# Kernel optimization log

Measured on AMD Instinct MI355X. Metric: run time of the kernel, lower is better.

## Reference

```python
"""Hybrid bidirectional encoder trunk: DEPTH layers, each with
  (1) adaLN-modulated pre-RMSNorm -> ONE combined input projection whose columns are split into three
      parallel head groups (Hymba style):
        A: 2-D neighbourhood attention on the 64-wide token grid (QK-norm, 2-D relative position bias),
        B: multi-head latent attention (low-rank q / kv, decoupled shared rotary key, QK-norm),
        C: gated short convolution y = B * conv3(C * x_in) (centred depthwise width-3),
      per-head output RMSNorm, concatenation over head groups, ONE output projection, adaLN-gated residual;
  (2) adaLN-modulated pre-RMSNorm -> SwiGLU FFN -> adaLN-gated residual.
Inputs: x (BATCH, SEQ, D_MODEL) f32, c (BATCH, D_MODEL) f32, positions (BATCH, SEQ) int32,
per-layer parameters stacked on a leading DEPTH axis. Output: (BATCH, SEQ, D_MODEL).
"""
import jax, jax.numpy as jnp
from jax import lax

D_MODEL = 1024
BATCH = 4
SEQ = 8192
DEPTH = 2

GRID_W = 64
HEAD_DIM = 64
NA_HEADS = D_MODEL // 256
NA_WIDTH = NA_HEADS * HEAD_DIM
NA_KR_MAX = 8
NA_KC = 16
MLA_HEADS = D_MODEL // 128
MLA_NOPE = 64
MLA_ROPE = 32
MLA_V = 64
MLA_Q_RANK = 384
MLA_KV_RANK = 256
MLA_WIDTH = MLA_HEADS * MLA_V
ROPE_THETA = 10000.0
Q_BLOCK = 128
CONV_WIDTH = D_MODEL // 4
CONV_K = 3
D_MIX = NA_WIDTH + MLA_WIDTH + CONV_WIDTH
D_IN = 3 * NA_WIDTH + MLA_Q_RANK + MLA_KV_RANK + MLA_ROPE + 3 * CONV_WIDTH
OUT_GROUPS = D_MIX // HEAD_DIM
D_FF = -(-8 * D_MODEL // (3 * 256)) * 256
EPS = 1e-6


def rms_norm(x, g):
    xf = x.astype(jnp.float32)
    y = xf * lax.rsqrt(jnp.mean(xf * xf, axis=-1, keepdims=True) + EPS)
    return (y * g.astype(jnp.float32)).astype(x.dtype)


def ada_norm(x, g, shift, scale):
    return rms_norm(x, g) * (1 + scale) + shift


def rope_tables(positions):
    inv = ROPE_THETA ** (-jnp.arange(0, MLA_ROPE, 2, dtype=jnp.float32) / MLA_ROPE)
    ang = positions.astype(jnp.float32)[..., None] * inv
    return jnp.cos(ang), jnp.sin(ang)


def apply_rope(x, cos, sin):
    xf = x.astype(jnp.float32)
    x1, x2 = jnp.split(xf, 2, axis=-1)
    return jnp.concatenate([x1 * cos - x2 * sin, x2 * cos + x1 * sin], axis=-1).astype(x.dtype)


def neighbourhood_attention(q, k, v, rpb):
    b, t, h, dh = q.shape
    rows = t // GRID_W
    kr = min(NA_KR_MAX, rows)
    kc = NA_KC
    qg = q.reshape(b, rows, GRID_W, h, dh)
    kg = k.reshape(b, rows, GRID_W, h, dh)
    vg = v.reshape(b, rows, GRID_W, h, dh)
    r = jnp.arange(rows)
    row_start = jnp.clip(r - kr // 2, 0, rows - kr)
    row_idx = row_start[:, None] + jnp.arange(kr)[None, :]
    k_band = kg[:, row_idx]
    v_band = vg[:, row_idx]
    s = jnp.einsum('brqhd,brjwhd->bhrqjw', qg, k_band).astype(jnp.float32) * (dh ** -0.5)
    cols = jnp.arange(GRID_W)
    col_start = jnp.clip(cols - kc // 2, 0, GRID_W - kc)
    col_ok = (cols[None, :] >= col_start[:, None]) & (cols[None, :] < col_start[:, None] + kc)
    dr_i = row_idx - r[:, None] + NA_KR_MAX - 1
    dc_i = jnp.clip(cols[None, :] - cols[:, None] + kc - 1, 0, 2 * kc - 2)
    bias = rpb[:, dr_i[:, None, :, None], dc_i[None, :, None, :]]
    s = jnp.where(col_ok[:, None, :], s + bias.astype(jnp.float32)[None], -jnp.inf)
    p = jax.nn.softmax(s.reshape(b, h, rows, GRID_W, kr * GRID_W), axis=-1)
    p = p.reshape(s.shape).astype(v.dtype)
    o = jnp.einsum('bhrqjw,brjwhd->brqhd', p, v_band)
    return o.reshape(b, t, h * dh)


def latent_attention(c_q, c_kv, k_rope, q_a_g, kv_a_g, w_uq, w_ukv, qn_g, kn_g, qr_g, kr_g, cos, sin):
    b, t, _ = c_q.shape
    q = (rms_norm(c_q, q_a_g) @ w_uq).reshape(b, t, MLA_HEADS, MLA_NOPE + MLA_ROPE)
    kv = (rms_norm(c_kv, kv_a_g) @ w_ukv).reshape(b, t, MLA_HEADS, MLA_NOPE + MLA_V)
    q_nope = rms_norm(q[..., :MLA_NOPE], qn_g)
    q_rope = apply_rope(rms_norm(q[..., MLA_NOPE:], qr_g), cos[:, :, None], sin[:, :, None])
    k_nope = rms_norm(kv[..., :MLA_NOPE], kn_g)
    v = kv[..., MLA_NOPE:]
    k_r = apply_rope(rms_norm(k_rope, kr_g), cos, sin)
    scale = (MLA_NOPE + MLA_ROPE) ** -0.5
    nb = t // Q_BLOCK

    def to_blocks(a):
        return jnp.moveaxis(a.reshape(b, nb, Q_BLOCK, *a.shape[2:]), 1, 0)

    def block(qs):
        qn, qr = qs
        s = jnp.einsum('bqhd,bkhd->bhqk', qn, k_nope) + jnp.einsum('bqhr,bkr->bhqk', qr, k_r)
        p = jax.nn.softmax(s.astype(jnp.float32) * scale, axis=-1).astype(v.dtype)
        return jnp.einsum('bhqk,bkhd->bqhd', p, v)

    o = lax.map(block, (to_blocks(q_nope), to_blocks(q_rope)))
    return jnp.moveaxis(o, 0, 1).reshape(b, t, MLA_WIDTH)


def short_conv(x_in, gate_b, gate_c, conv_w, conv_b):
    u = gate_c * x_in
    y = lax.conv_general_dilated(u, conv_w[:, None, :], window_strides=(1,),
                                 padding=((CONV_K // 2, CONV_K // 2),),
                                 dimension_numbers=('NWC', 'WIO', 'NWC'),
                                 feature_group_count=CONV_WIDTH) + conv_b
    return gate_b * y


def setup_inputs(seed: int = 0) -> dict:
    key = jax.random.key(seed)
    ks = jax.random.split(key, 24)
    f32 = jnp.float32

    def dense(k, shape, fan_in, mult=1.0):
        return jax.random.normal(k, shape, f32) * (mult * fan_in ** -0.5)

    def gain(k, shape):
        return 1.0 + 0.05 * jax.random.normal(k, shape, f32)

    def small(k, shape, s):
        return s * jax.random.normal(k, shape, f32)

    L = DEPTH
    return {
        'x': jax.random.normal(ks[0], (BATCH, SEQ, D_MODEL), f32),
        'c': jax.random.normal(ks[1], (BATCH, D_MODEL), f32),
        'positions': jnp.broadcast_to(jnp.arange(SEQ, dtype=jnp.int32), (BATCH, SEQ)),
        'norm1_g': gain(ks[2], (L, D_MODEL)),
        'norm2_g': gain(ks[3], (L, D_MODEL)),
        'w_ada': dense(ks[4], (L, D_MODEL, 6 * D_MODEL), D_MODEL, 0.5),
        'b_ada': small(ks[5], (L, 6 * D_MODEL), 0.02),
        'w_in': dense(ks[6], (L, D_MODEL, D_IN), D_MODEL),
        'na_q_g': gain(ks[7], (L, HEAD_DIM)),
        'na_k_g': gain(ks[8], (L, HEAD_DIM)),
        'na_rpb': small(ks[9], (L, NA_HEADS, 2 * NA_KR_MAX - 1, 2 * NA_KC - 1), 0.05),
        'mla_q_a_g': gain(ks[10], (L, MLA_Q_RANK)),
        'mla_kv_a_g': gain(ks[11], (L, MLA_KV_RANK)),
        'mla_w_uq': dense(ks[12], (L, MLA_Q_RANK, MLA_HEADS * (MLA_NOPE + MLA_ROPE)), MLA_Q_RANK),
        'mla_w_ukv': dense(ks[13], (L, MLA_KV_RANK, MLA_HEADS * (MLA_NOPE + MLA_V)), MLA_KV_RANK),
        'mla_qn_g': gain(ks[14], (L, MLA_NOPE)),
        'mla_kn_g': gain(ks[15], (L, MLA_NOPE)),
        'mla_qr_g': gain(ks[16], (L, MLA_ROPE)),
        'mla_kr_g': gain(ks[17], (L, MLA_ROPE)),
        'conv_w': dense(ks[18], (L, CONV_K, CONV_WIDTH), CONV_K),
        'conv_b': small(ks[19], (L, CONV_WIDTH), 0.02),
        'out_norm_g': gain(ks[20], (L, D_MIX)),
        'w_out': dense(ks[21], (L, D_MIX, D_MODEL), D_MIX),
        'w_gu': dense(ks[22], (L, D_MODEL, 2 * D_FF), D_MODEL),
        'w_down': dense(ks[23], (L, D_FF, D_MODEL), D_FF),
    }


def reference(x, c, positions, norm1_g, norm2_g, w_ada, b_ada, w_in, na_q_g, na_k_g, na_rpb,
              mla_q_a_g, mla_kv_a_g, mla_w_uq, mla_w_ukv, mla_qn_g, mla_kn_g, mla_qr_g, mla_kr_g,
              conv_w, conv_b, out_norm_g, w_out, w_gu, w_down):
    b, t, _ = x.shape
    cos, sin = rope_tables(positions)
    c_act = jax.nn.silu(c)
    i0 = 3 * NA_WIDTH
    i1 = i0 + MLA_Q_RANK
    i2 = i1 + MLA_KV_RANK
    i3 = i2 + MLA_ROPE
    for l in range(DEPTH):
        mod = c_act @ w_ada[l] + b_ada[l]
        sh1, sc1, g1, sh2, sc2, g2 = jnp.split(mod[:, None, :], 6, axis=-1)
        h = ada_norm(x, norm1_g[l], sh1, sc1)
        proj = h @ w_in[l]
        na_qkv, c_q, c_kv, k_rope, conv_in = jnp.split(proj, [i0, i1, i2, i3], axis=-1)
        q, k, v = jnp.split(na_qkv, 3, axis=-1)
        q = rms_norm(q.reshape(b, t, NA_HEADS, HEAD_DIM), na_q_g[l])
        k = rms_norm(k.reshape(b, t, NA_HEADS, HEAD_DIM), na_k_g[l])
        v = v.reshape(b, t, NA_HEADS, HEAD_DIM)
        y_na = neighbourhood_attention(q, k, v, na_rpb[l])
        y_mla = latent_attention(c_q, c_kv, k_rope, mla_q_a_g[l], mla_kv_a_g[l], mla_w_uq[l],
                                 mla_w_ukv[l], mla_qn_g[l], mla_kn_g[l], mla_qr_g[l], mla_kr_g[l],
                                 cos, sin)
        x_in, gate_b, gate_c = jnp.split(conv_in, 3, axis=-1)
        y_conv = short_conv(x_in, gate_b, gate_c, conv_w[l], conv_b[l])
        mixed = jnp.concatenate([y_na, y_mla, y_conv], axis=-1)
        mixed = rms_norm(mixed.reshape(b, t, OUT_GROUPS, HEAD_DIM),
                         out_norm_g[l].reshape(OUT_GROUPS, HEAD_DIM)).reshape(b, t, D_MIX)
        x = x + g1 * (mixed @ w_out[l])
        h2 = ada_norm(x, norm2_g[l], sh2, sc2)
        gt, up = jnp.split(h2 @ w_gu[l], 2, axis=-1)
        x = x + g2 * ((jax.nn.silu(gt) * up) @ w_down[l])
    return x
```

## Files before the change

### kernel.hip

```cpp
#include <hip/hip_runtime.h>
#include <hip/hip_cooperative_groups.h>
#include <cstdio>
#include <cstdint>
#include <cmath>
namespace cg = cooperative_groups;
namespace pg8 {
#define PG8_LAS __attribute__((address_space(3)))
typedef unsigned short bf16_t;
typedef short bf16x8 __attribute__((ext_vector_type(8)));
typedef float f32x4 __attribute__((ext_vector_type(4)));
typedef unsigned u32x4 __attribute__((ext_vector_type(4)));
constexpr int BM = 256, BK = 64, HALF = 128, HTB = HALF * BK * 2  , STAGE_BYTES = 8 * HTB, NXCD = 8, WGM = 8;

__host__ __device__ __forceinline__ int lds_byte(int r, int c) { const int st = (r >> 4) * 2 + (c >> 5), rr = r & 15, cc = c & 31, ob = rr * 64 + cc * 2; return st * 1024 + (ob ^ (((ob >> 9) & 1) << 5)); }
__host__ __device__ __forceinline__ void stage_rc(int b, int& R, int& C) { const int st = b / 1024, sb = b % 1024, swz = sb ^ (((sb >> 9) & 1) << 5); R = (st >> 1) * 16 + swz / 64; C = (st & 1) * 32 + (swz % 64) / 2; }
__host__ __device__ __forceinline__ int perm32(int rho) { const int n = rho >> 4, i = rho & 15; return 8 * (i >> 2) + 4 * n + (i & 3); }

struct Unit { int pm, pn; };
struct Gemm { const bf16_t* A; const bf16_t* Bt; int M, N, K, lda; };

struct StaticOrder {
    int nM, nN, nwg, G, c;
    __host__ __device__ void init(int M, int N, int G_, int c_) { nM = M / BM; nN = N / BM; nwg = nM * nN; G = G_; c = c_; }
    __host__ __device__ bool next(int i, Unit& u) const {
// ... 254 lines not shown
        for (int m = 0; m < 4; ++m) { const float rs = rsqrtf(ssq[row0 + ai * 128 + m * 16] * (1.f / D) + EPS);
#pragma unroll
            for (int bj = 0; bj < 2; ++bj)
#pragma unroll
                for (int n = 0; n < 2; ++n) acc[ai][bj][m][n] = acc[ai][bj][m][n] * rs + bv[bj][n]; }
}
struct EpiIn {
    static constexpr bool PERM = true, AFTER_DRAIN = false;
    unsigned char* ws; int l; const float *qg, *kg, *krg; float qscale;
    __device__ __forceinline__ void operator()(f32x4 (&acc)[2][2][4][2], const pg8::Unit& u, int wr, int wc, int fr, int fq) const {
        const int row0 = u.pm * 256 + wr * 64 + fr;
        bf16_t* qna = (bf16_t*)(ws + WS_QNA); bf16_t* kna = (bf16_t*)(ws + WS_KNA); bf16_t* vna = (bf16_t*)(ws + WS_VNA); bf16_t* P = (bf16_t*)(ws + WS_P); bf16_t* KR = (bf16_t*)(ws + WS_KR);
        const float* ssq = (const float*)(ws + WS_SSQ) + (size_t)(2 * l) * M; const float* bias = (const float*)(ws + WS_BIASIN) + (size_t)l * 4 * N_IN;
        float* ssq_cq = (float*)(ws + WS_SSQ2) + (size_t)(2 * l) * M; float* ssq_ckv = ssq_cq + M;
        const float* cosT = (const float*)(ws + WS_COS); const float* sinT = (const float*)(ws + WS_SIN);
        epi_apply_norm(acc, row0, u.pn * 256 + wc * 32 + fq * 8, ssq, bias + (size_t)(u.pm >> 5) * N_IN);
        bf16_t* dst; int ld = 256; bool norm = false; const float* g = qg; float scl = 1.f;
        if (u.pn == 0) { dst = qna + wc * 64; norm = true; scl = qscale; }
        else if (u.pn == 1) { dst = kna + wc * 64; norm = true; g = kg; }
        else if (u.pn == 2) { dst = vna + wc * 64; }
        else { dst = P + (u.pn - 3) * 256 + wc * 64; ld = 1536; }
        epi_store_heads(acc, row0, fq, norm, g, scl, dst, ld);
        if (u.pn >= 3 && u.pn <= 5) {
            const bool is_cq = (u.pn == 3) || (u.pn == 4 && wc < 2);
            if (is_cq || u.pn == 5) {
                float* sd = is_cq ? ssq_cq : ssq_ckv;
#pragma unroll
                for (int ai = 0; ai < 2; ++ai)
#pragma unroll
                    for (int m = 0; m < 4; ++m) { float ss = 0.f;
#pragma unroll
                        for (int bj = 0; bj < 2; ++bj)
#pragma unroll
                            for (int n = 0; n < 2; ++n) { const f32x4 v = acc[ai][bj][m][n]; ss += (v[0] * v[0] + v[1] * v[1]) + (v[2] * v[2] + v[3] * v[3]); }
                        ss = sum_fq(ss);
                        if (fq == 0) atomicAdd(sd + row0 + ai * 128 + m * 16, ss); }
            } else if (wc == 2) {
                const f32x4 ga = *(const f32x4*)(krg + 8 * fq), gb = *(const f32x4*)(krg + 8 * fq + 4);
#pragma unroll
                for (int ai = 0; ai < 2; ++ai)
#pragma unroll
                    for (int m = 0; m < 4; ++m) { const size_t row = (size_t)(row0 + ai * 128 + m * 16);
                        const f32x4 x0 = acc[ai][0][m][0], x1 = acc[ai][0][m][1];
                        float ss = (x0[0] * x0[0] + x0[1] * x0[1]) + (x0[2] * x0[2] + x0[3] * x0[3]) + (x1[0] * x1[0] + x1[1] * x1[1]) + (x1[2] * x1[2] + x1[3] * x1[3]);
                        ss = sum_fq(ss);
                        const float r = rsqrtf(ss * (1.f / 32.f) + EPS);
                        const f32x4 y0 = x0 * r * ga, y1 = x1 * r * gb;
                        f32x4 q0, q1;
#pragma unroll
                        for (int i = 0; i < 4; ++i) { q0[i] = other_half(y0[i]); q1[i] = other_half(y1[i]); }
                        const f32x4 c0 = *(const f32x4*)(cosT + row * 16 + 8 * (fq & 1)), c1 = *(const f32x4*)(cosT + row * 16 + 8 * (fq & 1) + 4);
                        const f32x4 s0 = *(const f32x4*)(sinT + row * 16 + 8 * (fq & 1)), s1 = *(const f32x4*)(sinT + row * 16 + 8 * (fq & 1) + 4);
                        const f32x4 o0 = (fq < 2) ? y0 * c0 - q0 * s0 : y0 * c0 + q0 * s0, o1 = (fq < 2) ? y1 * c1 - q1 * s1 : y1 * c1 + q1 * s1;
                        u32x4 w; w.x = pg8::cvt_pk_bf16(o0[0], o0[1]); w.y = pg8::cvt_pk_bf16(o0[2], o0[3]); w.z = pg8::cvt_pk_bf16(o1[0], o1[1]); w.w = pg8::cvt_pk_bf16(o1[2], o1[3]);
                        *(u32x4*)(KR + row * 32 + 8 * fq) = w; }
            }
        }
    }
};
struct EpiHeads {
    static constexpr bool PERM = true, AFTER_DRAIN = false;
    bf16_t *A, *B; const float* g; const float* ssq; float scl, invk; int ldB, pad_;
    __device__ __forceinline__ void operator()(const f32x4 (&acc)[2][2][4][2], const pg8::Unit& u, int wr, int wc, int fr, int fq) const {
        const int row0 = u.pm * 256 + wr * 64 + fr;
        const bool norm = u.pn < 2;
        bf16_t* dst = norm ? A + (4 * u.pn + wc) * 64 : B + (4 * (u.pn - 2) + wc) * 64;
        epi_store_heads(acc, row0, fq, norm, g, scl, dst, norm ? 512 : ldB, ssq, invk);
    }
};
struct EpiRes {
    static constexpr bool PERM = true, AFTER_DRAIN = false;
    const float* xin; float* xout; const float* gate;
    bf16_t* hn; const float* an; float* ssqn;
    __device__ __forceinline__ void operator()(const f32x4 (&acc)[2][2][4][2], const pg8::Unit& u, int wr, int wc, int fr, int fq) const {
        const int row0 = u.pm * 256 + wr * 64 + fr;
        const float* gp = gate + (size_t)(u.pm >> 5) * NMOD;
        float sq[2][4];
#pragma unroll
        for (int ai = 0; ai < 2; ++ai)
#pragma unroll
            for (int m = 0; m < 4; ++m) sq[ai][m] = 0.f;
#pragma unroll
        for (int bj = 0; bj < 2; ++bj) {
            const int col = u.pn * 256 + wc * 64 + bj * 32 + fq * 8;
            const f32x4 gv0 = *(const f32x4*)(gp + col), gv1 = *(const f32x4*)(gp + col + 4);
            f32x4 av0 = {0.f, 0.f, 0.f, 0.f}, av1 = av0; if (hn) { av0 = *(const f32x4*)(an + (size_t)(u.pm >> 5) * D + col); av1 = *(const f32x4*)(an + (size_t)(u.pm >> 5) * D + col + 4); }
#pragma unroll
            for (int ai = 0; ai < 2; ++ai)
#pragma unroll
                for (int m = 0; m < 4; ++m) { const size_t off = (size_t)(row0 + ai * 128 + m * 16) * D + col;
                    const f32x4 x0 = *(const f32x4*)(xin + off) + gv0 * acc[ai][bj][m][0], x1 = *(const f32x4*)(xin + off + 4) + gv1 * acc[ai][bj][m][1];
                    *(f32x4*)(xout + off) = x0; *(f32x4*)(xout + off + 4) = x1;
                    if (hn) { const f32x4 h0 = x0 * av0, h1 = x1 * av1; u32x4 w; w.x = pg8::cvt_pk_bf16(h0[0], h0[1]); w.y = pg8::cvt_pk_bf16(h0[2], h0[3]); w.z = pg8::cvt_pk_bf16(h1[0], h1[1]); w.w = pg8::cvt_pk_bf16(h1[2], h1[3]);
                        *(u32x4*)(hn + off) = w;
                        sq[ai][m] += (x0[0] * x0[0] + x0[1] * x0[1]) + (x0[2] * x0[2] + x0[3] * x0[3]) + (x1[0] * x1[0] + x1[1] * x1[1]) + (x1[2] * x1[2] + x1[3] * x1[3]); } }
        }
        if (hn) {
#pragma unroll
            for (int ai = 0; ai < 2; ++ai)
#pragma unroll
                for (int m = 0; m < 4; ++m) { float s = sq[ai][m]; s = sum_fq(s);
                    if (fq == 0) atomicAdd(ssqn + row0 + ai * 128 + m * 16, s); }
        }
    }
};
__device__ __forceinline__ float silu_f(float x) { return x * __builtin_amdgcn_rcpf(1.f + __builtin_amdgcn_exp2f(-x * LOG2E)); }
struct EpiGU {
    static constexpr bool PERM = true, AFTER_DRAIN = false;
    bf16_t* act; const float *ssq, *bias;
    __device__ __forceinline__ void operator()(f32x4 (&acc)[2][2][4][2], const pg8::Unit& u, int wr, int wc, int fr, int fq) const {
        const int row0 = u.pm * 256 + wr * 64 + fr;
        epi_apply_norm(acc, row0, u.pn * 256 + wc * 32 + fq * 8, ssq, bias + (size_t)(u.pm >> 5) * N_GU);
#pragma unroll
        for (int ai = 0; ai < 2; ++ai)
#pragma unroll
            for (int m = 0; m < 4; ++m) {
                bf16_t* rowp = act + (size_t)(row0 + ai * 128 + m * 16) * DFF + u.pn * 128 + wc * 32 + fq * 8;
                float v[8];
#pragma unroll
                for (int n = 0; n < 2; ++n)
#pragma unroll
                    for (int i = 0; i < 4; ++i) v[4 * n + i] = silu_f(acc[ai][0][m][n][i]) * acc[ai][1][m][n][i];
                u32x4 w; w.x = pg8::cvt_pk_bf16(v[0], v[1]); w.y = pg8::cvt_pk_bf16(v[2], v[3]); w.z = pg8::cvt_pk_bf16(v[4], v[5]); w.w = pg8::cvt_pk_bf16(v[6], v[7]);
                *(u32x4*)rowp = w;
            }
    }
};

namespace att {
typedef short bf16x8 __attribute__((ext_vector_type(8)));
typedef short s16x4 __attribute__((ext_vector_type(4)));
typedef float f32x16 __attribute__((ext_vector_type(16)));
constexpr int KBUF = 64 * 208, OFF_K = 0, OFF_V = 2 * KBUF, OFF_BIAS = OFF_V + 2 * 8192, OFF_OST = 49152;
__device__ __forceinline__ s16x4 vtr(const LAS unsigned char* p) { return __builtin_bit_cast(s16x4, __builtin_amdgcn_ds_read_tr16_b64_v4i16((LAS s16x4*)p)); }
__device__ __forceinline__ float half_max(float m) { auto rr = __builtin_amdgcn_permlane32_swap(__float_as_uint(m), __float_as_uint(m), false, false); return fmaxf(__uint_as_float(rr[0]), __uint_as_float(rr[1])); }
__device__ __forceinline__ float half_sum(float m) { auto rr = __builtin_amdgcn_permlane32_swap(__float_as_uint(m), __float_as_uint(m), false, false); return __uint_as_float(rr[0]) + __uint_as_float(rr[1]); }

template <bool NA>
__device__ __forceinline__ void attn_unit(LAS unsigned char* lds, int b, int h, int ublk,
        const bf16_t* __restrict__ Qa, int ldq, const bf16_t* __restrict__ Qb,
        const bf16_t* __restrict__ Ka, int ldk, const bf16_t* __restrict__ Kb,
        const bf16_t* __restrict__ Vg, int ldv,
        const float* __restrict__ rpb, const float* __restrict__ og, bf16_t* __restrict__ outp,
        const float* __restrict__ cosT, const float* __restrict__ sinT, const float* __restrict__ qrg, float qrs,
        const float* __restrict__ kgn1, const float* __restrict__ kgn2) {
    constexpr int NDS = NA ? 4 : 6, KSTR = NA ? 144 : 208;
    int tid_ = threadIdx.x; asm volatile("" : "+v"(tid_));
    const int tid = tid_, lane = tid & 63, wid = __builtin_amdgcn_readfirstlane(tid >> 6), r32 = lane & 31, hi = lane >> 5;
    int t_lo, t_hi, w_lo, w_hi, qc = 0, cs = 0, R = 0; size_t tokq;
    if (NA) { const int R0 = 4 * ublk; R = R0 + (wid >> 1); qc = 32 * (wid & 1) + r32;
        t_lo = min(max(R0 - 4, 0), 120); t_hi = min(max(R0 - 1, 0), 120) + 8; w_lo = min(max(R - 4, 0), 120); w_hi = w_lo + 8;
        cs = min(max(qc - 8, 0), 48); tokq = (size_t)b * T + R * 64 + qc; }
    else { t_lo = 0; t_hi = T / 64; w_lo = 0; w_hi = T / 64; tokq = (size_t)b * T + ublk * 256 + wid * 32 + r32; }
    const int srow = tid >> 3, sc = tid & 7;
    const bf16_t* kg = Ka + ((size_t)b * T + srow) * ldk + h * 64 + sc * 8;
    const bf16_t* vg = Vg + ((size_t)b * T + srow) * ldv + h * 64 + sc * 8;
    const bf16_t* kg2 = NA ? Ka : Kb + ((size_t)b * T + (tid >> 2)) * 32 + (tid & 3) * 8;
    const int kdst = srow * KSTR + sc * 16, vdst = (sc >> 2) * 4096 + srow * 64 + (sc & 3) * 16, kdst2 = (tid >> 2) * KSTR + 128 + (tid & 3) * 16;
    const bool do_k2 = !NA && tid < 256;
    u32x4 kr, vr, kr2 = {0u, 0u, 0u, 0u};
    kr = *(const u32x4*)(kg + (size_t)t_lo * 64 * ldk); vr = *(const u32x4*)(vg + (size_t)t_lo * 64 * ldv);
    if (do_k2) kr2 = *(const u32x4*)(kg2 + (size_t)t_lo * 64 * 32);
    bf16x8 qf[NDS];
    { const bf16_t* qp = Qa + tokq * ldq + h * 64 + hi * 8;
#pragma unroll
      for (int ds = 0; ds < 4; ++ds) qf[ds] = *(const bf16x8*)(qp + ds * 16);
      if (!NA) { const bf16_t* qp2 = Qb + tokq * 256 + h * 32 + hi * 8;
          const u32x4 ua = *(const u32x4*)qp2, ub = *(const u32x4*)(qp2 + 16);
          float x1[8], x2[8]; float ss = 0.f;
#pragma unroll
          for (int i = 0; i < 4; ++i) { x1[2 * i] = bf_lo(ua[i]); x1[2 * i + 1] = bf_hi(ua[i]); x2[2 * i] = bf_lo(ub[i]); x2[2 * i + 1] = bf_hi(ub[i]); }
#pragma unroll
          for (int i = 0; i < 8; ++i) ss += x1[i] * x1[i] + x2[i] * x2[i];
          const float rs = rsqrtf(half_sum(ss) * (1.f / 32.f) + EPS) * qrs;
          u32x4 wa, wb;
#pragma unroll
          for (int i = 0; i < 4; ++i) {
              float o1[2], o2[2];
#pragma unroll
              for (int j = 0; j < 2; ++j) { const int e = 8 * hi + 2 * i + j; const float cc = cosT[tokq * 16 + e], sn = sinT[tokq * 16 + e];
                  const float y1 = x1[2 * i + j] * rs * qrg[e], y2 = x2[2 * i + j] * rs * qrg[16 + e];
                  o1[j] = y1 * cc - y2 * sn; o2[j] = y2 * cc + y1 * sn; }
              wa[i] = pg8::cvt_pk_bf16(o1[0], o1[1]); wb[i] = pg8::cvt_pk_bf16(o2[0], o2[1]); }
          qf[NDS - 2] = __builtin_bit_cast(bf16x8, wa); qf[NDS - 1] = __builtin_bit_cast(bf16x8, wb); } }
    if (NA) { if (tid < 480) { const int dr = tid >> 5, dc = tid & 31; ((LAS float*)(lds + OFF_BIAS))[tid] = dc < 31 ? rpb[dr * 31 + dc] * LOG2E : 0.f; } }
    float mref;
    { float qn2 = 0.f;
#pragma unroll
      for (int ds = 0; ds < NDS; ++ds) { const u32x4 u = __builtin_bit_cast(u32x4, qf[ds]);
#pragma unroll
          for (int i = 0; i < 4; ++i) { const float a = bf_lo(u[i]), bq = bf_hi(u[i]); qn2 += a * a + bq * bq; } }
      qn2 = half_sum(qn2);
      float g1 = kgn1[lane]; g1 *= g1;
      float g2 = 0.f; if (!NA) { g2 = kgn2[lane & 31]; g2 *= g2; }
      float bm = 0.f; if (NA) { for (int i = lane; i < 15 * 31; i += 64) bm = fmaxf(bm, rpb[i]); }
      g1 = wave_max(g1); g2 = wave_max(g2); if (NA) bm = wave_max(bm);
      mref = sqrtf(qn2 * (64.f * g1 + 32.f * g2)) * 1.02f + 1.f + bm * LOG2E; }
    f32x16 negm;
#pragma unroll
    for (int r = 0; r < 16; ++r) negm[r] = -mref;
    *(LAS u32x4*)(lds + OFF_K + kdst) = kr; *(LAS u32x4*)(lds + OFF_V + vdst) = vr;
    if (do_k2) *(LAS u32x4*)(lds + OFF_K + kdst2) = kr2;
    __syncthreads();
    float l_run = 0.f;
    f32x16 o0 = {}, o1 = {};
    const int pim = (r32 & 0x13) | ((r32 & 4) << 1) | ((r32 & 8) >> 1);
    const int koff = pim * KSTR + hi * 16;
    const int voff = (8 * hi + ((lane & 15) >> 2)) * 64 + (16 * ((lane >> 4) & 1) + 4 * (lane & 3)) * 2;
    for (int t = t_lo; t < t_hi; ++t) {
        const int cur = (t - t_lo) & 1;
        const bool more = t + 1 < t_hi;
        if (more) { kr = *(const u32x4*)(kg + (size_t)(t + 1) * 64 * ldk); vr = *(const u32x4*)(vg + (size_t)(t + 1) * 64 * ldv);
            if (do_k2) kr2 = *(const u32x4*)(kg2 + (size_t)(t + 1) * 64 * 32); }
        if (t >= w_lo && t < w_hi) {
            const LAS unsigned char* a0 = lds + OFF_K + cur * KBUF + koff;
            f32x16 p0, p1;
            bf16x8 kf[2 * NDS];
#pragma unroll
            for (int ds = 0; ds < NDS; ++ds) { kf[2 * ds] = *(const LAS bf16x8*)(a0 + ds * 32); kf[2 * ds + 1] = *(const LAS bf16x8*)(a0 + 32 * KSTR + ds * 32); }
            __builtin_amdgcn_sched_barrier(0);
#pragma unroll
            for (int ds = 0; ds < NDS; ++ds) {
                if (ds == 0) { p0 = __builtin_amdgcn_mfma_f32_32x32x16_bf16(kf[0], qf[0], negm, 0, 0, 0); p1 = __builtin_amdgcn_mfma_f32_32x32x16_bf16(kf[1], qf[0], negm, 0, 0, 0); }
                else { p0 = __builtin_amdgcn_mfma_f32_32x32x16_bf16(kf[2 * ds], qf[ds], p0, 0, 0, 0); p1 = __builtin_amdgcn_mfma_f32_32x32x16_bf16(kf[2 * ds + 1], qf[ds], p1, 0, 0, 0); }
            }
            const LAS unsigned char* va = lds + OFF_V + cur * 8192 + voff;
            s16x4 vl0[4], vh0[4], vl1[4], vh1[4];
#pragma unroll
            for (int s = 0; s < 4; ++s) { vl0[s] = vtr(va + s * 1024); vh0[s] = vtr(va + s * 1024 + 256); vl1[s] = vtr(va + 4096 + s * 1024); vh1[s] = vtr(va + 4096 + s * 1024 + 256); }
            __builtin_amdgcn_sched_barrier(0);
            if (NA) {
                const LAS float* bt = (const LAS float*)(lds + OFF_BIAS) + (t - R + 7) * 32;
#pragma unroll
                for (int r = 0; r < 16; ++r) {
                    const int kc0 = 16 * (r >> 3) + 8 * hi + (r & 7), kc1 = kc0 + 32;
                    const int i0 = min(max(kc0 - qc + 15, 0), 30), i1 = min(max(kc1 - qc + 15, 0), 30);
                    p0[r] = ((unsigned)(kc0 - cs) < 16u) ? p0[r] + bt[i0] : -1e30f;
                    p1[r] = ((unsigned)(kc1 - cs) < 16u) ? p1[r] + bt[i1] : -1e30f;
                }
            }
            float ps0 = 0.f, ps1 = 0.f;
#pragma unroll
            for (int r = 0; r < 16; ++r) { p0[r] = __builtin_amdgcn_exp2f(p0[r]); p1[r] = __builtin_amdgcn_exp2f(p1[r]); ps0 += p0[r]; ps1 += p1[r]; }
            l_run += ps0 + ps1;
            bf16x8 pb[4];
#pragma unroll
            for (int s = 0; s < 4; ++s) { const int bs = 8 * (s & 1); u32x4 w;
                if (s < 2) { w.x = pg8::cvt_pk_bf16(p0[bs], p0[bs + 1]); w.y = pg8::cvt_pk_bf16(p0[bs + 2], p0[bs + 3]); w.z = pg8::cvt_pk_bf16(p0[bs + 4], p0[bs + 5]); w.w = pg8::cvt_pk_bf16(p0[bs + 6], p0[bs + 7]); }
                else { w.x = pg8::cvt_pk_bf16(p1[bs], p1[bs + 1]); w.y = pg8::cvt_pk_bf16(p1[bs + 2], p1[bs + 3]); w.z = pg8::cvt_pk_bf16(p1[bs + 4], p1[bs + 5]); w.w = pg8::cvt_pk_bf16(p1[bs + 6], p1[bs + 7]); }
                pb[s] = __builtin_bit_cast(bf16x8, w); }
#pragma unroll
            for (int s = 0; s < 4; ++s) {
                const bf16x8 vf0 = {vl0[s][0], vl0[s][1], vl0[s][2], vl0[s][3], vh0[s][0], vh0[s][1], vh0[s][2], vh0[s][3]}, vf1 = {vl1[s][0], vl1[s][1], vl1[s][2], vl1[s][3], vh1[s][0], vh1[s][1], vh1[s][2], vh1[s][3]};
                o0 = __builtin_amdgcn_mfma_f32_32x32x16_bf16(vf0, pb[s], o0, 0, 0, 0);
                o1 = __builtin_amdgcn_mfma_f32_32x32x16_bf16(vf1, pb[s], o1, 0, 0, 0);
            }
        }
        if (more) { const int nb = cur ^ 1;
            *(LAS u32x4*)(lds + OFF_K + nb * KBUF + kdst) = kr; *(LAS u32x4*)(lds + OFF_V + nb * 8192 + vdst) = vr;
            if (do_k2) *(LAS u32x4*)(lds + OFF_K + nb * KBUF + kdst2) = kr2; }
        __syncthreads();
    }
    const float inv = 1.f / half_sum(l_run);
    float ss = 0.f;
#pragma unroll
    for (int r = 0; r < 16; ++r) { o0[r] *= inv; o1[r] *= inv; ss += o0[r] * o0[r] + o1[r] * o1[r]; }
    ss = half_sum(ss);
    const float rn = rsqrtf(ss * (1.f / 64.f) + EPS);
    LAS unsigned char* stg = lds + OFF_OST + wid * 4608;
#pragma unroll
    for (int rq = 0; rq < 4; ++rq) {
        const int d0 = 8 * rq + 4 * hi;
        const f32x4 g0 = *(const f32x4*)(og + d0), g1 = *(const f32x4*)(og + 32 + d0);
        u32x2 w0, w1;
        w0.x = pg8::cvt_pk_bf16(o0[4 * rq] * rn * g0[0], o0[4 * rq + 1] * rn * g0[1]); w0.y = pg8::cvt_pk_bf16(o0[4 * rq + 2] * rn * g0[2], o0[4 * rq + 3] * rn * g0[3]);
        w1.x = pg8::cvt_pk_bf16(o1[4 * rq] * rn * g1[0], o1[4 * rq + 1] * rn * g1[1]); w1.y = pg8::cvt_pk_bf16(o1[4 * rq + 2] * rn * g1[2], o1[4 * rq + 3] * rn * g1[3]);
        *(LAS u32x2*)(stg + r32 * 144 + d0 * 2) = w0; *(LAS u32x2*)(stg + r32 * 144 + (32 + d0) * 2) = w1;
    }
    LDS_WAIT();
    bf16_t* ob = outp + (tokq - r32) * 1024;
#pragma unroll
    for (int i = 0; i < 4; ++i) { const int row = i * 8 + (lane >> 3), ch = lane & 7;
        const u32x4 v = *(const LAS u32x4*)(stg + row * 144 + ch * 16);
        *(u32x4*)(ob + (size_t)row * 1024 + ch * 8) = v; }
    LDS_WAIT();
}
}

#define XB_TMO      128
#define XB_XCNT(j)  (256  + 64 * (j))
#define XB_XSUB(j)  (1280 + 64 * (j))
#define XB_XGEN(j)  (2304 + 64 * (j))
#define XB_TOP      3328
#define XB_TOPGEN   3392
#define XCD_BAR_WORDS 3456
#define XB_SPIN_CAP (1u << 18)

__device__ __forceinline__ unsigned xb_ld(unsigned* p)              { return __hip_atomic_load(p, __ATOMIC_RELAXED, __HIP_MEMORY_SCOPE_AGENT); }
__device__ __forceinline__ unsigned xb_add(unsigned* p, unsigned v) { return __hip_atomic_fetch_add(p, v, __ATOMIC_RELAXED, __HIP_MEMORY_SCOPE_AGENT); }
__device__ __forceinline__ unsigned xb_xcc_id() { return (unsigned)__builtin_amdgcn_s_getreg((3 << 11) | 20) & 0xFu; }
#define XB_SPIN(cond, bar) do { unsigned _sp = 0; while (cond) { __builtin_amdgcn_s_sleep(1); \
    if ((++_sp & 255u) == 0u) { if (xb_ld(&(bar)[XB_TMO])) break; if (_sp > XB_SPIN_CAP) { atomicAdd(&(bar)[XB_TMO], 1u); break; } } } } while (0)

struct XcdBarrier {
    unsigned* bar; unsigned x;
    volatile LAS unsigned* st;
};

__device__ __forceinline__ XcdBarrier xcd_barrier_post(unsigned* bar, volatile LAS unsigned* st) {
    XcdBarrier b; b.bar = bar; b.x = xb_xcc_id(); b.st = st;
    if (threadIdx.x == 0) (void)xb_add(&bar[XB_XCNT(b.x)], 1u);
    return b;
}
__device__ __forceinline__ void xcd_barrier_complete(unsigned* bar, unsigned x, unsigned& nloc, unsigned& nx) {
    const unsigned G = gridDim.x * gridDim.y * gridDim.z;
    unsigned sum, cnt, mine, sp = 0u;
    for (;;) {
        sum = 0u; cnt = 0u; mine = 0u;
#pragma unroll
        for (unsigned j = 0; j < 16; ++j) { const unsigned c = xb_ld(&bar[XB_XCNT(j)]); sum += c; cnt += (c > 0u) ? 1u : 0u; mine = (j == x) ? c : mine; }
        if (sum == G) break;
        __builtin_amdgcn_s_sleep(1);
        if ((++sp & 255u) == 0u) { if (xb_ld(&bar[XB_TMO])) break; if (sp > XB_SPIN_CAP) { atomicAdd(&bar[XB_TMO], 1u); break; } }
    }
    nloc = mine > 0u ? mine : 1u; nx = cnt > 0u ? cnt : 1u;
}

__device__ __forceinline__ void xcd_barrier(const XcdBarrier& b) {
    asm volatile("s_waitcnt vmcnt(0)" ::: "memory");
    __syncthreads();
    if (threadIdx.x == 0) {
        unsigned* bar = b.bar;
        __builtin_amdgcn_s_waitcnt(0);
        unsigned nloc = b.st[0], nx = b.st[1];
        if (nloc == 0u) { xcd_barrier_complete(bar, b.x, nloc, nx); b.st[0] = nloc; b.st[1] = nx; }
        const unsigned old = xb_add(&bar[XB_XSUB(b.x)], 1u);
        const unsigned gen = old / nloc;
        if (old + 1u == (gen + 1u) * nloc) {
            __builtin_amdgcn_fence(__ATOMIC_RELEASE, "agent");
            asm volatile("s_waitcnt vmcnt(0)" ::: "memory");
            const unsigned og = xb_add(&bar[XB_TOP], 1u);
            const unsigned tg = og / nx;
            if (og + 1u == (tg + 1u) * nx) xb_add(&bar[XB_TOPGEN], 1u);
            else XB_SPIN(xb_ld(&bar[XB_TOPGEN]) == tg, bar);
            __builtin_amdgcn_fence(__ATOMIC_ACQUIRE, "agent");
            xb_add(&bar[XB_XGEN(b.x)], 1u);
            asm volatile("s_waitcnt vmcnt(0)" ::: "memory");
        } else {
            XB_SPIN(xb_ld(&bar[XB_XGEN(b.x)]) == gen, bar);
            __builtin_amdgcn_fence(__ATOMIC_ACQUIRE, "agent");
            asm volatile("s_waitcnt vmcnt(0)" ::: "memory");
        }
    }
    __syncthreads();
}

struct Params {
    const float* in[25]; float* out; unsigned char* ws;
    int ph_lo, ph_hi, coop, pad;
    float inv_freq[16];
};
constexpr int NPHASES = 1 + 9 * DEPTH;
constexpr int LDS_BYTES = 131072 + 1024;

__global__ void __launch_bounds__(NTHREADS) fwd_kernel(Params p) {
    extern __shared__ __attribute__((aligned(16))) unsigned char lds_raw[];
    LAS unsigned char* lds = (LAS unsigned char*)lds_raw;
    const int G = gridDim.x, bid = blockIdx.x;
#define PHASE_IDS() int tid = threadIdx.x; asm volatile("" : "+v"(tid)); const int lane = tid & 63, wave = __builtin_amdgcn_readfirstlane(tid >> 6); const int gw = bid * NWAVES + wave; (void)gw; (void)lane
    const int vcu = (G % 8 == 0) ? (bid % 8) * (G / 8) + bid / 8 : bid;
    const int NGW = G * NWAVES;
    unsigned char* ws = p.ws;
    const float* x0 = p.in[0]; const float* cvec = p.in[1]; const int* pos = (const int*)p.in[2];
    float* mod = (float*)(ws + WS_MOD); float* cosT = (float*)(ws + WS_COS); float* sinT = (float*)(ws + WS_SIN);
    bf16_t* H = (bf16_t*)(ws + WS_H); bf16_t* Vb = (bf16_t*)(ws + WS_V); float* SSQ2 = (float*)(ws + WS_SSQ2);
    float* XA = (float*)(ws + WS_XA);
    float* SSQ = (float*)(ws + WS_SSQ); float* BIASIN = (float*)(ws + WS_BIASIN); float* BIASGU = (float*)(ws + WS_BIASGU); float* AVEC = (float*)(ws + WS_AVEC);
    bf16_t* QNA = (bf16_t*)(ws + WS_QNA); bf16_t* KNA = (bf16_t*)(ws + WS_KNA); bf16_t* VNA = (bf16_t*)(ws + WS_VNA);
    bf16_t* P = (bf16_t*)(ws + WS_P); bf16_t* QN = (bf16_t*)(ws + WS_QN); bf16_t* KN = (bf16_t*)(ws + WS_KN); bf16_t* QR = (bf16_t*)(ws + WS_QR);
    bf16_t* KR = (bf16_t*)(ws + WS_KR); bf16_t* MIX = (bf16_t*)(ws + WS_MIX); bf16_t* ACT = (bf16_t*)(ws + WS_ACT);
    cg::grid_group grid = cg::this_grid();
    const int lo = p.ph_lo, hi = p.ph_hi;
#ifndef REP_P0
#define REP_P0 0
#endif
#ifndef REP_MASK
#define REP_MASK 0
#endif
#ifndef PH_MASK
#define PH_MASK 0x3ff
#endif
#define IN_PH(k) (lo <= (k) && (k) < hi)
#define IN_PHL(c) (((PH_MASK >> ((c) + 1)) & 1) && lo <= (pb + (c)) && (pb + (c)) < hi)
#define SEAM(k) do { if (IN_PH(k) && IN_PH((k) + 1)) xcd_barrier(xbar); } while (0)
    LAS unsigned* misc = (LAS unsigned*)(lds + 131072);
    unsigned* barw = (unsigned*)(ws + WS_BAR);
    if (threadIdx.x < 16) misc[threadIdx.x] = 0u;
    if (p.coop && bid == 0) for (int i = threadIdx.x; i < XCD_BAR_WORDS; i += NTHREADS) __hip_atomic_store(barw + i, 0u, __ATOMIC_RELAXED, __HIP_MEMORY_SCOPE_AGENT);
    __syncthreads();
    XcdBarrier xbar; xbar.bar = barw; xbar.x = 0; xbar.st = (volatile LAS unsigned*)misc;

    if ((PH_MASK & 1) && IN_PH(0)) for (int rep0_ = 0; rep0_ <= REP_P0; ++rep0_) {
        PHASE_IDS();
        { LAS float* red = (LAS float*)lds; LAS float* sc = (LAS float*)(lds + 8192);
          for (int i = tid; i < 4 * D; i += NTHREADS) { const float cv = cvec[i]; sc[i] = cv / (1.f + __expf(-cv)); }
          __syncthreads();
          for (int item = bid; item < 2 * NMOD / 64; item += G) {
            const int col = item * 64 + lane, l = col / NMOD, j = col % NMOD;
            const float* wp = p.in[5] + ((size_t)l * D + wave * 128) * NMOD + j;
            const LAS float* scw = sc + wave * 128;
            float a0 = 0.f, a1 = 0.f, a2 = 0.f, a3 = 0.f;
#pragma unroll 1
            for (int k0 = 0; k0 < 128; k0 += 32) { float w[32];
#pragma unroll
                for (int k = 0; k < 32; ++k) w[k] = wp[(size_t)(k0 + k) * NMOD];
#pragma unroll
                for (int k = 0; k < 32; ++k) { a0 += scw[k0 + k] * w[k]; a1 += scw[D + k0 + k] * w[k]; a2 += scw[2 * D + k0 + k] * w[k]; a3 += scw[3 * D + k0 + k] * w[k]; } }
            red[(wave * 4 + 0) * 64 + lane] = a0; red[(wave * 4 + 1) * 64 + lane] = a1; red[(wave * 4 + 2) * 64 + lane] = a2; red[(wave * 4 + 3) * 64 + lane] = a3;
            __syncthreads();
            if (wave < 4) { float s = p.in[6][(size_t)l * NMOD + j];
#pragma unroll
                for (int kc = 0; kc < 8; ++kc) s += red[(kc * 4 + wave) * 64 + lane];
                mod[((size_t)l * 4 + wave) * NMOD + j] = s; }
            __syncthreads();
          } }
        for (int i = bid * NTHREADS + tid; i < 3 * M; i += G * NTHREADS) SSQ[M + i] = 0.f;
        for (int i = bid * NTHREADS + tid; i < 4 * M; i += G * NTHREADS) SSQ2[i] = 0.f;
        for (int i = bid * NTHREADS + tid; i < M * 16; i += G * NTHREADS) {
            const int row = i >> 4, e = i & 15;
            const float ang = (float)pos[row] * p.inv_freq[e];
            double rev = (double)ang * 0.15915494309189535; rev -= rint(rev);
            const float fr = (float)rev;
            cosT[i] = __builtin_amdgcn_cosf(fr); sinT[i] = __builtin_amdgcn_sinf(fr);
        }
        { LAS float* scr = (LAS float*)(lds + wave * 16384);
          constexpr int I0 = (N_IN / 32) * (D / 64), I1 = (N_UQ / 32) * (K_UQ / 64), I2 = (N_UKV / 32) * (K_UKV / 64), I3 = (D / 32) * (D / 64), I4 = (N_GU / 32) * (D / 64), I5 = (D / 32) * (DFF / 64);
          constexpr int IPL = I0 + I1 + I2 + I3 + I4 + I5;
          for (int it = gw; it < DEPTH * IPL; it += NGW) {
            const int l = it / IPL; int r = it % IPL;
            bf16_t* wl = (bf16_t*)(ws + WS_W + (size_t)l * W_LAYER);
            if (r < I0) { transpose_item(p.in[7] + (size_t)l * D * D_IN, D, D_IN, 0, (bf16_t*)((unsigned char*)wl + WO_IN), scr, r, N_IN / 32, lane); continue; } r -= I0;
            if (r < I1) { transpose_item(p.in[13] + (size_t)l * K_UQ * N_UQ, K_UQ, N_UQ, 1, (bf16_t*)((unsigned char*)wl + WO_UQ), scr, r, N_UQ / 32, lane, p.in[11] + (size_t)l * K_UQ); continue; } r -= I1;
            if (r < I2) { transpose_item(p.in[14] + (size_t)l * K_UKV * N_UKV, K_UKV, N_UKV, 2, (bf16_t*)((unsigned char*)wl + WO_UKV), scr, r, N_UKV / 32, lane, p.in[12] + (size_t)l * K_UKV); continue; } r -= I2;
            if (r < I3) { transpose_item(p.in[22] + (size_t)l * D * D, D, D, 3, (bf16_t*)((unsigned char*)wl + WO_OUT), scr, r, D / 32, lane); continue; } r -= I3;
            if (r < I4) { transpose_item(p.in[23] + (size_t)l * D * N_GU, D, N_GU, 4, (bf16_t*)((unsigned char*)wl + WO_GU), scr, r, N_GU / 32, lane); continue; } r -= I4;
            transpose_item(p.in[24] + (size_t)l * DFF * D, DFF, D, 5, (bf16_t*)((unsigned char*)wl + WO_DOWN), scr, r, D / 32, lane);
          } }
    }
    if (p.coop) { grid.sync(); xbar = xcd_barrier_post(barw, (volatile LAS unsigned*)misc); }

    for (int l = 0; l < DEPTH; ++l) {
        const int pb = 1 + 9 * l;
        const float* xin = (l == 0) ? x0 : p.out;
        const float* modl = mod + (size_t)l * 4 * NMOD;
        const unsigned char* wl = ws + WS_W + (size_t)l * W_LAYER;
        if (l == 0) {
        if (IN_PHL(0)) for (int rep_ = 0; rep_ <= ((REP_MASK >> 0) & 1); ++rep_) {
            PHASE_IDS();
            for (int i = bid * NTHREADS + tid; i < 2 * 2 * 4 * D; i += G * NTHREADS) {
                const int k = i & (D - 1), b = (i >> 10) & 3, which = (i >> 12) & 1, l2 = i >> 13;
                AVEC[i] = p.in[3 + which][(size_t)l2 * D + k] * (1.f + mod[((size_t)l2 * 4 + b) * NMOD + (which ? 4 : 1) * D + k]);
            }
            for (int rr = gw; rr < 2 * (N_IN + N_GU); rr += NGW) {
                const int l2 = rr / (N_IN + N_GU), r2 = rr % (N_IN + N_GU); const bool isgu = r2 >= N_IN; const int n = isgu ? r2 - N_IN : r2;
                const bf16_t* wrow = (const bf16_t*)(ws + WS_W + (size_t)l2 * W_LAYER + (isgu ? WO_GU : WO_IN)) + (size_t)n * D + 16 * lane;
                const u32x4 wa = *(const u32x4*)wrow, wb = *(const u32x4*)(wrow + 8);
                float wv[16];
#pragma unroll
                for (int i = 0; i < 4; ++i) { wv[2 * i] = bf_lo(wa[i]); wv[2 * i + 1] = bf_hi(wa[i]); wv[8 + 2 * i] = bf_lo(wb[i]); wv[8 + 2 * i + 1] = bf_hi(wb[i]); }
                float s4[4];
#pragma unroll
                for (int b = 0; b < 4; ++b) { const float* sh = mod + ((size_t)l2 * 4 + b) * NMOD + (isgu ? 3 : 0) * D + 16 * lane; float s = 0.f;
#pragma unroll
                    for (int i = 0; i < 16; ++i) s += sh[i] * wv[i];
                    s4[b] = wave_sum(s); }
                if (lane < 4) { float* bo = isgu ? BIASGU + ((size_t)l2 * 4 + lane) * N_GU + n : BIASIN + ((size_t)l2 * 4 + lane) * N_IN + n;
                    *bo = lane == 0 ? s4[0] : lane == 1 ? s4[1] : lane == 2 ? s4[2] : s4[3]; }
            }
            const float* gn = p.in[3] + (size_t)l * D;
            for (int m0 = gw * 16; m0 < M; m0 += NGW * 16) {
                const int b = m0 / T; const float* mb = modl + (size_t)b * NMOD;
                f32x4 a[4];
#pragma unroll
                for (int j = 0; j < 4; ++j) { const int cc = 4 * lane + 256 * j; a[j] = *(const f32x4*)(gn + cc) * (*(const f32x4*)(mb + D + cc) + 1.f); }
                for (int r = 0; r < 16; ++r) {
                    const f32x4* xr = (const f32x4*)(xin + (size_t)(m0 + r) * D) + lane;
                    f32x4 v[4]; float ss = 0.f;
#pragma unroll
                    for (int j = 0; j < 4; ++j) { v[j] = xr[64 * j]; ss += (v[j][0] * v[j][0] + v[j][1] * v[j][1]) + (v[j][2] * v[j][2] + v[j][3] * v[j][3]); }
                    ss = wave_sum(ss);
                    if (lane == 0) SSQ[m0 + r] = ss;
                    u32x2* o8 = (u32x2*)(H + (size_t)(m0 + r) * D) + lane;
#pragma unroll
                    for (int j = 0; j < 4; ++j) { const f32x4 o = v[j] * a[j]; u32x2 w; w.x = pg8::cvt_pk_bf16(o[0], o[1]); w.y = pg8::cvt_pk_bf16(o[2], o[3]); o8[64 * j] = w; }
                }
            }
        }
        SEAM(pb + 0);
        }
        if (IN_PHL(1)) for (int rep_ = 0; rep_ <= ((REP_MASK >> 1) & 1); ++rep_) {
            pg8::Gemm g{H, (const bf16_t*)(wl + WO_IN), M, N_IN, D, D}; pg8::StaticOrder S; S.init(M, N_IN, G, bid);
            EpiIn E{ws, l, p.in[8] + l * 64, p.in[9] + l * 64, p.in[18] + l * 32, 0.125f * LOG2E};
            pg8::gemm_phase<EpiIn, pg8::StaticOrder, true, true>(lds, g, S, E);
        }
        SEAM(pb + 1);
        if (IN_PHL(3)) for (int rep_ = 0; rep_ <= ((REP_MASK >> 3) & 1); ++rep_) {
            { PHASE_IDS();
              const float* cw = p.in[19] + (size_t)l * 3 * 256; const float* cb = p.in[20] + (size_t)l * 256; const float* ong = p.in[21] + (size_t)l * D + 768;
              const f32x4 w0 = *(const f32x4*)(cw + 4 * lane), w1 = *(const f32x4*)(cw + 256 + 4 * lane), w2 = *(const f32x4*)(cw + 512 + 4 * lane), cbv = *(const f32x4*)(cb + 4 * lane), ogv = *(const f32x4*)(ong + 4 * lane);
              for (int m0 = gw * 16; m0 < M; m0 += NGW * 16) {
#pragma unroll 1
                for (int hb = 0; hb < 2; ++hb) {
                    const int mb0 = m0 + 8 * hb, tb0 = mb0 % T, seq0 = mb0 - tb0;
                    u32x2 xi[10], gc[10], gbu[8];
#pragma unroll
                    for (int i = 0; i < 10; ++i) { const int tt = min(max(tb0 - 1 + i, 0), T - 1); const bf16_t* q = P + (size_t)(seq0 + tt) * 1536;
                        xi[i] = *(const u32x2*)(q + 768 + 4 * lane); gc[i] = *(const u32x2*)(q + 1280 + 4 * lane); }
#pragma unroll
                    for (int r = 0; r < 8; ++r) gbu[r] = *(const u32x2*)(P + (size_t)(mb0 + r) * 1536 + 1024 + 4 * lane);
                    f32x4 uu[10];
#pragma unroll
                    for (int i = 0; i < 10; ++i) { const int tt = tb0 - 1 + i; const float mk = (tt >= 0 && tt < T) ? 1.f : 0.f;
                        uu[i] = (f32x4){bf_lo(xi[i].x) * bf_lo(gc[i].x), bf_hi(xi[i].x) * bf_hi(gc[i].x), bf_lo(xi[i].y) * bf_lo(gc[i].y), bf_hi(xi[i].y) * bf_hi(gc[i].y)} * mk; }
#pragma unroll
                    for (int r = 0; r < 8; ++r) {
                        const f32x4 gb = {bf_lo(gbu[r].x), bf_hi(gbu[r].x), bf_lo(gbu[r].y), bf_hi(gbu[r].y)};
                        const f32x4 y = gb * (w0 * uu[r] + w1 * uu[r + 1] + w2 * uu[r + 2] + cbv);
                        float ss = (y[0] * y[0] + y[1] * y[1]) + (y[2] * y[2] + y[3] * y[3]);
                        ss += __shfl_xor(ss, 1); ss += __shfl_xor(ss, 2); ss += __shfl_xor(ss, 4); ss += __shfl_xor(ss, 8);
                        const float rs = rsqrtf(ss * (1.f / 64.f) + EPS);
                        const f32x4 o = y * rs * ogv;
                        u32x2 w; w.x = pg8::cvt_pk_bf16(o[0], o[1]); w.y = pg8::cvt_pk_bf16(o[2], o[3]);
                        *(u32x2*)(MIX + (size_t)(mb0 + r) * D + 768 + 4 * lane) = w;
                    }
                }
              } }
#pragma unroll 1
            for (int which = 0; which < 2; ++which) {
                pg8::Gemm g{which ? P + 512 : P, (const bf16_t*)(wl + (which ? WO_UKV : WO_UQ)), M, which ? N_UKV : N_UQ, which ? K_UKV : K_UQ, 1536};
                pg8::StaticOrder S; S.init(M, g.N, G, bid);
                EpiHeads E{which ? KN : QN, which ? Vb : QR, which ? p.in[16] + l * 64 : p.in[15] + l * 64, SSQ2 + (size_t)(2 * l + which) * M,
                           which ? 1.f : 0.10206207261596575f * LOG2E, which ? 1.f / K_UKV : 1.f / K_UQ, which ? 512 : 256, 0};
                pg8::gemm_phase<EpiHeads, pg8::StaticOrder, true, true>(lds, g, S, E);
            }
        }
        SEAM(pb + 3);
        if (IN_PHL(4)) for (int rep_ = 0; rep_ <= ((REP_MASK >> 4) & 1); ++rep_) {
            const float* ong = p.in[21] + (size_t)l * D;
            for (int ui = vcu; ui < BATCH * 8 * 32; ui += G) {
                const int bh = ui >> 5, qb = ui & 31, b = bh >> 3, h = bh & 7;
                att::attn_unit<false>(lds, b, h, qb, QN, 512, QR, KN, 512, KR, Vb, 512, nullptr, ong + 256 + h * 64, MIX + 256 + h * 64, cosT, sinT, p.in[17] + l * 32, 0.10206207261596575f * LOG2E, p.in[16] + l * 64, p.in[18] + l * 32);
            }
            for (int ui = vcu; ui < BATCH * 4 * 32; ui += G) {
                const int bh = ui >> 5, gq = ui & 31, b = bh >> 2, h = bh & 3;
                att::attn_unit<true>(lds, b, h, gq, QNA, 256, nullptr, KNA, 256, nullptr, VNA, 256, p.in[10] + ((size_t)l * 4 + h) * 15 * 31, ong + h * 64, MIX + h * 64, nullptr, nullptr, nullptr, 0.f, p.in[9] + l * 64, nullptr);
            }
        }
        SEAM(pb + 4);
        if (IN_PHL(5)) for (int rep_ = 0; rep_ <= ((REP_MASK >> 5) & 1); ++rep_) {
            pg8::Gemm g{MIX, (const bf16_t*)(wl + WO_OUT), M, D, D, D}; pg8::StaticOrder S; S.init(M, D, G, bid);
            EpiRes E{xin, XA, modl + 2 * D, H, AVEC + (size_t)(2 * l + 1) * 4 * D, SSQ + (size_t)(2 * l + 1) * M};
            pg8::gemm_phase<EpiRes, pg8::StaticOrder, true, true>(lds, g, S, E);
        }
        SEAM(pb + 5);
        if (IN_PHL(7)) for (int rep_ = 0; rep_ <= ((REP_MASK >> 7) & 1); ++rep_) {
            pg8::Gemm g{H, (const bf16_t*)(wl + WO_GU), M, N_GU, D, D}; pg8::StaticOrder S; S.init(M, N_GU, G, bid);
            EpiGU E{ACT, SSQ + (size_t)(2 * l + 1) * M, BIASGU + (size_t)l * 4 * N_GU};
            pg8::gemm_phase<EpiGU, pg8::StaticOrder, false, true>(lds, g, S, E);
        }
        SEAM(pb + 7);
        if (IN_PHL(8)) for (int rep_ = 0; rep_ <= ((REP_MASK >> 8) & 1); ++rep_) {
            pg8::Gemm g{ACT, (const bf16_t*)(wl + WO_DOWN), M, D, DFF, DFF}; pg8::StaticOrder S; S.init(M, D, G, bid);
            EpiRes E{XA, p.out, modl + 5 * D, (l + 1 < DEPTH) ? H : nullptr, AVEC + (size_t)(2 * (l + 1)) * 4 * D, SSQ + (size_t)(2 * (l + 1)) * M};
            pg8::gemm_phase<EpiRes, pg8::StaticOrder, true, true>(lds, g, S, E);
        }
        SEAM(pb + 8);
    }
#undef IN_PH
#undef IN_PHL
#undef SEAM
}

#ifndef N_LAUNCH_MODE
#define N_LAUNCH_MODE 1
#endif
extern "C" void kernel_launch(void* const* d_in, const int* in_sizes, int n_in, void* d_out, int out_size, void* d_ws, size_t ws_size, hipStream_t stream) {
    static int grid = 0;
    if (grid == 0) {
        if (n_in != 25 || out_size != M * D || ws_size < WS_END) { fprintf(stderr, "kernel_launch: unexpected shapes (n_in %d out %d ws %zu)\n", n_in, out_size, ws_size); grid = -1; return; }
        int dev = 0, cus = 0, per_cu = 0;
        hipGetDevice(&dev); hipDeviceGetAttribute(&cus, hipDeviceAttributeMultiprocessorCount, dev);
        if (hipFuncSetAttribute((const void*)fwd_kernel, hipFuncAttributeMaxDynamicSharedMemorySize, LDS_BYTES) != hipSuccess) { fprintf(stderr, "kernel_launch: hipFuncSetAttribute failed\n"); grid = -1; return; }
        if (hipOccupancyMaxActiveBlocksPerMultiprocessor(&per_cu, (const void*)fwd_kernel, NTHREADS, LDS_BYTES) != hipSuccess || per_cu < 1) { fprintf(stderr, "kernel_launch: occupancy query says %d\n", per_cu); per_cu = 1; }
        (void)hipGetLastError();
        grid = cus;
    }
    if (grid < 0) return;
    Params p{};
    for (int i = 0; i < 25; ++i) p.in[i] = (const float*)d_in[i];
    p.out = (float*)d_out; p.ws = (unsigned char*)d_ws;
    for (int e = 0; e < 16; ++e) p.inv_freq[e] = (float)pow(10000.0, -(double)(2 * e) / 32.0);
#if N_LAUNCH_MODE == 1
    p.ph_lo = 0; p.ph_hi = NPHASES; p.coop = 1;
    void* args[] = {&p};
    hipError_t e = hipLaunchCooperativeKernel((const void*)fwd_kernel, dim3(grid), dim3(NTHREADS), args, LDS_BYTES, stream);
    if (e != hipSuccess) fprintf(stderr, "cooperative launch failed: %s (grid %d)\n", hipGetErrorString(e), grid);
#else
    for (int ph = 0; ph < NPHASES; ++ph) {
        p.ph_lo = ph; p.ph_hi = ph + 1; p.coop = 0;
        hipLaunchKernelGGL(fwd_kernel, dim3(grid), dim3(NTHREADS), LDS_BYTES, stream, p);
    }
#endif
}
```

Baseline: 3.554 ms.

## Stream attention K/V tiles into LDS with direct global-to-LDS DMA loads

Replaces the register-staged K/V prefetch in the attention unit (global load into VGPRs, then LDS store after compute) with global_load_lds direct copies issued for the next tile at the start of each iteration, so data lands in the double-buffered LDS without passing through registers. Source addresses are remapped per wave and lane so the linear DMA writes match the existing padded K stride and V layout, including the extra rotary-key chunk for MLA. This frees registers and removes the LDS store instructions. It relies on the DMA completing before the barrier and on the lane-to-byte mapping being correct. Separately, it flips a template flag on the gate/up GEMM phase, likely enabling the same direct-to-LDS path there.

After: 3.445 ms. -3.1%, faster.

```diff
diff --git a/kernel.hip b/kernel.hip
--- a/kernel.hip
+++ b/kernel.hip
@@ -430,15 +430,21 @@
         t_lo = min(max(R0 - 4, 0), 120); t_hi = min(max(R0 - 1, 0), 120) + 8; w_lo = min(max(R - 4, 0), 120); w_hi = w_lo + 8;
         cs = min(max(qc - 8, 0), 48); tokq = (size_t)b * T + R * 64 + qc; }
     else { t_lo = 0; t_hi = T / 64; w_lo = 0; w_hi = T / 64; tokq = (size_t)b * T + ublk * 256 + wid * 32 + r32; }
-    const int srow = tid >> 3, sc = tid & 7;
-    const bf16_t* kg = Ka + ((size_t)b * T + srow) * ldk + h * 64 + sc * 8;
-    const bf16_t* vg = Vg + ((size_t)b * T + srow) * ldv + h * 64 + sc * 8;
-    const bf16_t* kg2 = NA ? Ka : Kb + ((size_t)b * T + (tid >> 2)) * 32 + (tid & 3) * 8;
-    const int kdst = srow * KSTR + sc * 16, vdst = (sc >> 2) * 4096 + srow * 64 + (sc & 3) * 16, kdst2 = (tid >> 2) * KSTR + 128 + (tid & 3) * 16;
-    const bool do_k2 = !NA && tid < 256;
-    u32x4 kr, vr, kr2 = {0u, 0u, 0u, 0u};
-    kr = *(const u32x4*)(kg + (size_t)t_lo * 64 * ldk); vr = *(const u32x4*)(vg + (size_t)t_lo * 64 * ldv);
-    if (do_k2) kr2 = *(const u32x4*)(kg2 + (size_t)t_lo * 64 * 32);
+    constexpr int SPR = KSTR / 16, DCH = NA ? 8 : 12;
+    const bool has_k1 = wid + 8 < SPR;
+    const bf16_t *ks0, *ks1, *vs0; size_t kst0, kst1;
+#define ATT_KSRC(PIECE, SRC, STEP) do { const int s_ = 64 * (PIECE) + lane, row_ = s_ / SPR, c_ = s_ - row_ * SPR, cc_ = (c_ == DCH) ? 0 : c_; \
+        if (NA || cc_ < 8) { SRC = Ka + ((size_t)b * T + row_) * ldk + h * 64 + cc_ * 8; STEP = (size_t)64 * ldk; } \
+        else { SRC = Kb + ((size_t)b * T + row_) * 32 + (cc_ - 8) * 8; STEP = (size_t)64 * 32; } } while (0)
+    ATT_KSRC(wid, ks0, kst0);
+    ATT_KSRC(has_k1 ? wid + 8 : wid, ks1, kst1);
+#undef ATT_KSRC
+    { const int s_ = 64 * wid + lane, dh_ = s_ >> 8, row_ = (s_ >> 2) & 63, c3_ = s_ & 3; vs0 = Vg + ((size_t)b * T + row_) * ldv + h * 64 + (dh_ * 4 + c3_) * 8; }
+#define ATT_DMA(TILE, BUF) do { \
+        __builtin_amdgcn_global_load_lds((const unsigned*)(ks0 + (size_t)(TILE) * kst0), (LAS unsigned*)(lds + OFF_K + (BUF) * KBUF + wid * 1024), 16, 0, 0); \
+        if (has_k1) __builtin_amdgcn_global_load_lds((const unsigned*)(ks1 + (size_t)(TILE) * kst1), (LAS unsigned*)(lds + OFF_K + (BUF) * KBUF + (wid + 8) * 1024), 16, 0, 0); \
+        __builtin_amdgcn_global_load_lds((const unsigned*)(vs0 + (size_t)(TILE) * 64 * ldv), (LAS unsigned*)(lds + OFF_V + (BUF) * 8192 + wid * 1024), 16, 0, 0); } while (0)
+    ATT_DMA(t_lo, 0);
     bf16x8 qf[NDS];
     { const bf16_t* qp = Qa + tokq * ldq + h * 64 + hi * 8;
 #pragma unroll
@@ -477,8 +483,6 @@
     f32x16 negm;
 #pragma unroll
     for (int r = 0; r < 16; ++r) negm[r] = -mref;
-    *(LAS u32x4*)(lds + OFF_K + kdst) = kr; *(LAS u32x4*)(lds + OFF_V + vdst) = vr;
-    if (do_k2) *(LAS u32x4*)(lds + OFF_K + kdst2) = kr2;
     __syncthreads();
     float l_run = 0.f;
     f32x16 o0 = {}, o1 = {};
@@ -488,8 +492,7 @@
     for (int t = t_lo; t < t_hi; ++t) {
         const int cur = (t - t_lo) & 1;
         const bool more = t + 1 < t_hi;
-        if (more) { kr = *(const u32x4*)(kg + (size_t)(t + 1) * 64 * ldk); vr = *(const u32x4*)(vg + (size_t)(t + 1) * 64 * ldv);
-            if (do_k2) kr2 = *(const u32x4*)(kg2 + (size_t)(t + 1) * 64 * 32); }
+        if (more) ATT_DMA(t + 1, cur ^ 1);
         if (t >= w_lo && t < w_hi) {
             const LAS unsigned char* a0 = lds + OFF_K + cur * KBUF + koff;
             f32x16 p0, p1;
@@ -534,11 +537,9 @@
                 o1 = __builtin_amdgcn_mfma_f32_32x32x16_bf16(vf1, pb[s], o1, 0, 0, 0);
             }
         }
-        if (more) { const int nb = cur ^ 1;
-            *(LAS u32x4*)(lds + OFF_K + nb * KBUF + kdst) = kr; *(LAS u32x4*)(lds + OFF_V + nb * 8192 + vdst) = vr;
-            if (do_k2) *(LAS u32x4*)(lds + OFF_K + nb * KBUF + kdst2) = kr2; }
         __syncthreads();
     }
+#undef ATT_DMA
     const float inv = 1.f / half_sum(l_run);
     float ss = 0.f;
 #pragma unroll
@@ -844,7 +845,7 @@
         if (IN_PHL(7)) for (int rep_ = 0; rep_ <= ((REP_MASK >> 7) & 1); ++rep_) {
             pg8::Gemm g{H, (const bf16_t*)(wl + WO_GU), M, N_GU, D, D}; pg8::StaticOrder S; S.init(M, N_GU, G, bid);
             EpiGU E{ACT, SSQ + (size_t)(2 * l + 1) * M, BIASGU + (size_t)l * 4 * N_GU};
-            pg8::gemm_phase<EpiGU, pg8::StaticOrder, false, true>(lds, g, S, E);
+            pg8::gemm_phase<EpiGU, pg8::StaticOrder, true, true>(lds, g, S, E);
         }
         SEAM(pb + 7);
         if (IN_PHL(8)) for (int rep_ = 0; rep_ <= ((REP_MASK >> 8) & 1); ++rep_) {
```
